# Kernel optimization log

Measured on AMD Instinct MI355X. Metric: run time of the kernel, lower is better.

Reference implementation:

```python
import math
import jax, jax.numpy as jnp
from jax import lax

D_MODEL = 2048
BATCH = 4
SEQ = 8192
DEPTH = 4
DEC_BATCH = 32
DEC_SEQ = 16

CHUNK = 64
N_MIXERS = 2
N_SSD_LAYERS = (DEPTH + 1) // 2
N_MLSTM_LAYERS = DEPTH // 2
CONV_W = 4
SSD_INNER = 2 * D_MODEL
SSD_HEADDIM = 64
SSD_HEADS = SSD_INNER // SSD_HEADDIM
SSD_GROUPS = 8
SSD_HPG = SSD_HEADS // SSD_GROUPS
SSD_DSTATE = 128
SSD_CONV_DIM = SSD_INNER + 2 * SSD_GROUPS * SSD_DSTATE
SSD_PROJ = SSD_INNER + SSD_CONV_DIM + SSD_HEADS
ML_INNER = 2 * D_MODEL
ML_HEADS = 8
ML_HEADDIM = ML_INNER // ML_HEADS
ML_PROJ = 3 * ML_INNER + 2 * ML_HEADS
DEEPNORM_ALPHA = (2 * DEPTH) ** 0.25
DEEPNORM_BETA = (8 * DEPTH) ** -0.25
LN_EPS = 1e-5
RMS_EPS = 1e-6


def layer_norm(x, g, b):
    xf = x.astype(jnp.float32)
    mu = jnp.mean(xf, axis=-1, keepdims=True)
    var = jnp.mean(jnp.square(xf - mu), axis=-1, keepdims=True)
    return ((xf - mu) * lax.rsqrt(var + LN_EPS) * g + b).astype(x.dtype)


def causal_conv(u, conv_state, w, b):
    T = u.shape[1]
    up = jnp.concatenate([conv_state.astype(u.dtype), u], axis=1)
    y = b + up[:, 0:T] * w[0]
    for k in range(1, CONV_W):
        y = y + up[:, k:k + T] * w[k]
    return y, up[:, -(CONV_W - 1):]


def to_chunks(a, L):
    B, T = a.shape[0], a.shape[1]
    return jnp.moveaxis(a.reshape((B, T // L, L) + a.shape[2:]), 1, 0)


def from_chunks(a):
    a = jnp.moveaxis(a, 0, 1)
    return a.reshape((a.shape[0], a.shape[1] * a.shape[2]) + a.shape[3:])


def ssd_scan(x, dt, A, Bm, Cm, h0):
    T = x.shape[1]
    L = min(CHUNK, T)
    causal = jnp.tril(jnp.ones((L, L), dtype=bool))

    def step(h, inp):
        xc, dtc, Bc, Cc = inp
        cum = jnp.cumsum(dtc * A, axis=1)
        seg = cum[:, :, None] - cum[:, None, :]
        decay = jnp.exp(jnp.where(causal[None, :, :, None, None], seg, -jnp.inf))
        cb = jnp.einsum('btgn,bsgn->btsg', Cc, Bc)
        w = cb[..., None] * decay * dtc[:, None]
        y = jnp.einsum('btsgh,bsghp->btghp', w, xc)
        y = y + jnp.einsum('btgn,bghpn->btghp', Cc, h) * jnp.exp(cum)[..., None]
        tail = jnp.exp(cum[:, -1:] - cum) * dtc
        h = h * jnp.exp(cum[:, -1])[..., None, None] + jnp.einsum(
            'bsghp,bsgn->bghpn', xc * tail[..., None], Bc)
        return h, y

    hT, ys = lax.scan(step, h0, (to_chunks(x, L), to_chunks(dt, L), to_chunks(Bm, L), to_chunks(Cm, L)))
    return from_chunks(ys), hT


def mlstm_scan(q, k, v, li, lf, C0, n0, m0):
    T = q.shape[1]
    L = min(CHUNK, T)
    causal = jnp.tril(jnp.ones((L, L), dtype=bool))

    def step(carry, inp):
        C, n, m = carry
        qc, kc, vc, lic, lfc = inp
        b = jnp.cumsum(lfc, axis=1)
        dmat = b[:, :, None] - b[:, None, :] + lic[:, None]
        dmat = jnp.where(causal[None, :, :, None], dmat, -jnp.inf)
        inter = b + m[:, None]
        m_t = jnp.maximum(inter, jnp.max(dmat, axis=2))
        s = jnp.einsum('bthd,bshd->btsh', qc, kc) * jnp.exp(dmat - m_t[:, :, None])
        g = jnp.exp(inter - m_t)
        num = jnp.einsum('btsh,bshd->bthd', s, vc) + g[..., None] * jnp.einsum('bthk,bhkv->bthv', qc, C)
        den = jnp.sum(s, axis=2) + g * jnp.einsum('bthk,bhk->bth', qc, n)
        h = num / jnp.maximum(jnp.abs(den), jnp.exp(-m_t))[..., None]
        m_new = m_t[:, -1]
        tail = jnp.exp(b[:, -1:] - b + lic - m_new[:, None])
        dec = jnp.exp(b[:, -1] + m - m_new)
        kt = kc * tail[..., None]
        C = dec[..., None, None] * C + jnp.einsum('bshk,bshv->bhkv', kt, vc)
        n = dec[..., None] * n + jnp.sum(kt, axis=1)
        return (C, n, m_new), h

    (CT, nT, mT), hs = lax.scan(step, (C0, n0, m0),
                                (to_chunks(q, L), to_chunks(k, L), to_chunks(v, L),
                                 to_chunks(li, L), to_chunks(lf, L)))
    return from_chunks(hs), CT, nT, mT


def ssd_mixer(x, conv_state, h0, w_in, conv_w, conv_b, dt_bias, A_log, D, norm_w, w_out):
    Bsz, T = x.shape[0], x.shape[1]
    proj = x @ w_in
    z = proj[..., :SSD_INNER]
    xBC = proj[..., SSD_INNER:SSD_INNER + SSD_CONV_DIM]
    dt_raw = proj[..., SSD_INNER + SSD_CONV_DIM:]
    xBC, new_conv = causal_conv(xBC, conv_state, conv_w, conv_b)
    xBC = jax.nn.silu(xBC).astype(jnp.float32)
    xs = xBC[..., :SSD_INNER].reshape(Bsz, T, SSD_GROUPS, SSD_HPG, SSD_HEADDIM)
    Bm = xBC[..., SSD_INNER:SSD_INNER + SSD_GROUPS * SSD_DSTATE].reshape(Bsz, T, SSD_GROUPS, SSD_DSTATE)
    Cm = xBC[..., SSD_INNER + SSD_GROUPS * SSD_DSTATE:].reshape(Bsz, T, SSD_GROUPS, SSD_DSTATE)
    dt = jax.nn.softplus(dt_raw.astype(jnp.float32) + dt_bias).reshape(Bsz, T, SSD_GROUPS, SSD_HPG)
    A = -jnp.exp(A_log.astype(jnp.float32)).reshape(SSD_GROUPS, SSD_HPG)
    h0 = h0.astype(jnp.float32).reshape(Bsz, SSD_GROUPS, SSD_HPG, SSD_HEADDIM, SSD_DSTATE)
    y, hT = ssd_scan(xs, dt, A, Bm, Cm, h0)
    y = y + D.astype(jnp.float32).reshape(SSD_GROUPS, SSD_HPG)[:, :, None] * xs
    y = y.reshape(Bsz, T, SSD_GROUPS, -1) * jax.nn.silu(z.astype(jnp.float32)).reshape(Bsz, T, SSD_GROUPS, -1)
    y = y * lax.rsqrt(jnp.mean(jnp.square(y), axis=-1, keepdims=True) + RMS_EPS)
    y = y.reshape(Bsz, T, SSD_INNER) * norm_w
    out = y.astype(x.dtype) @ w_out
    return out, new_conv, hT.reshape(Bsz, SSD_HEADS, SSD_HEADDIM, SSD_DSTATE)


def mlstm_mixer(x, conv_state, C0, n0, m0, w_in, conv_w, conv_b, w_q, w_k, w_v, b_i, b_f, norm_w, skip, w_out):
    Bsz, T = x.shape[0], x.shape[1]
    proj = x @ w_in
    xm = proj[..., :ML_INNER]
    z = proj[..., ML_INNER:2 * ML_INNER]
    o_pre = proj[..., 2 * ML_INNER:3 * ML_INNER]
    gi = proj[..., 3 * ML_INNER:3 * ML_INNER + ML_HEADS]
    gf = proj[..., 3 * ML_INNER + ML_HEADS:]
    xc, new_conv = causal_conv(xm, conv_state, conv_w, conv_b)
    xc = jax.nn.silu(xc).astype(jnp.float32).reshape(Bsz, T, ML_HEADS, ML_HEADDIM)
    xmh = xm.astype(jnp.float32).reshape(Bsz, T, ML_HEADS, ML_HEADDIM)
    q = jnp.einsum('bthd,hde->bthe', xc, w_q) * (ML_HEADDIM ** -0.5)
    k = jnp.einsum('bthd,hde->bthe', xc, w_k)
    v = jnp.einsum('bthd,hde->bthe', xmh, w_v)
    li = gi.astype(jnp.float32) + b_i
    lf = jax.nn.log_sigmoid(gf.astype(jnp.float32) + b_f)
    h, CT, nT, mT = mlstm_scan(q, k, v, li, lf, C0.astype(jnp.float32),
                               n0.astype(jnp.float32), m0.astype(jnp.float32))
    mu = jnp.mean(h, axis=-1, keepdims=True)
    var = jnp.mean(jnp.square(h - mu), axis=-1, keepdims=True)
    hn = (h - mu) * lax.rsqrt(var + LN_EPS) * norm_w
    o = jax.nn.sigmoid(o_pre.astype(jnp.float32)).reshape(Bsz, T, ML_HEADS, ML_HEADDIM)
    hcell = (o * hn).reshape(Bsz, T, ML_INNER) + skip * xc.reshape(Bsz, T, ML_INNER)
    y = hcell * jax.nn.silu(z.astype(jnp.float32))
    out = y.astype(x.dtype) @ w_out
    return out, new_conv, CT, nT, mT


def trunk(x, states, weights):
    ssd_conv, ssd_h, ml_conv, ml_C, ml_n, ml_m = states
    (ssd_w_in, ssd_conv_w, ssd_conv_b, ssd_dt_bias, ssd_A_log, ssd_D, ssd_norm_w, ssd_w_out,
     ml_w_in, ml_conv_w, ml_conv_b, ml_w_q, ml_w_k, ml_w_v, ml_b_i, ml_b_f, ml_norm_w, ml_skip, ml_w_out,
     ln_g, ln_b) = weights
    o_sc, o_sh, o_mc, o_mC, o_mn, o_mm = [], [], [], [], [], []
    for i in range(DEPTH):
        j = i // N_MIXERS
        if i % N_MIXERS == 0:
            y, c, h = ssd_mixer(x, ssd_conv[j], ssd_h[j], ssd_w_in[j], ssd_conv_w[j], ssd_conv_b[j],
                                ssd_dt_bias[j], ssd_A_log[j], ssd_D[j], ssd_norm_w[j], ssd_w_out[j])
            o_sc.append(c)
            o_sh.append(h)
        else:
            y, c, C, n, m = mlstm_mixer(x, ml_conv[j], ml_C[j], ml_n[j], ml_m[j], ml_w_in[j], ml_conv_w[j],
                                        ml_conv_b[j], ml_w_q[j], ml_w_k[j], ml_w_v[j], ml_b_i[j], ml_b_f[j],
                                        ml_norm_w[j], ml_skip[j], ml_w_out[j])
            o_mc.append(c)
            o_mC.append(C)
            o_mn.append(n)
            o_mm.append(m)
        x = layer_norm(DEEPNORM_ALPHA * x + y, ln_g[i], ln_b[i])
    return (x, jnp.stack(o_sc), jnp.stack(o_sh), jnp.stack(o_mc), jnp.stack(o_mC),
            jnp.stack(o_mn), jnp.stack(o_mm))


def setup_inputs(seed: int = 0) -> dict:
    key = jax.random.key(seed)
    ks = iter(jax.random.split(key, 48))
    f32 = jnp.float32

    def nrm(shape, s):
        return jax.random.normal(next(ks), shape, f32) * s

    NA, NB = N_SSD_LAYERS, N_MLSTM_LAYERS
    dt0 = jnp.exp(jax.random.uniform(next(ks), (NA, SSD_HEADS), f32, math.log(1e-3), math.log(1e-1)))
    b_f = jnp.broadcast_to(jnp.linspace(3.0, 6.0, ML_HEADS, dtype=f32), (NB, ML_HEADS)) + nrm((NB, ML_HEADS), 0.1)
    return {
        "x_prompt": nrm((BATCH, SEQ, D_MODEL), 1.0),
        "x_sample": nrm((DEC_BATCH, DEC_SEQ, D_MODEL), 1.0),
        "state_ssd_conv": nrm((NA, DEC_BATCH, CONV_W - 1, SSD_CONV_DIM), 1.0),
        "state_ssd_h": nrm((NA, DEC_BATCH, SSD_HEADS, SSD_HEADDIM, SSD_DSTATE), 0.1),
        "state_mlstm_conv": nrm((NB, DEC_BATCH, CONV_W - 1, ML_INNER), 1.0),
        "state_mlstm_C": nrm((NB, DEC_BATCH, ML_HEADS, ML_HEADDIM, ML_HEADDIM), 0.1),
        "state_mlstm_n": nrm((NB, DEC_BATCH, ML_HEADS, ML_HEADDIM), 0.1),
        "state_mlstm_m": nrm((NB, DEC_BATCH, ML_HEADS), 1.0),
        "ssd_w_in": nrm((NA, D_MODEL, SSD_PROJ), D_MODEL ** -0.5),
        "ssd_conv_w": nrm((NA, CONV_W, SSD_CONV_DIM), CONV_W ** -0.5),
        "ssd_conv_b": nrm((NA, SSD_CONV_DIM), 0.01),
        "ssd_dt_bias": dt0 + jnp.log(-jnp.expm1(-dt0)),
        "ssd_A_log": jnp.log(jax.random.uniform(next(ks), (NA, SSD_HEADS), f32, 1.0, 16.0)),
        "ssd_D": 1.0 + nrm((NA, SSD_HEADS), 0.1),
        "ssd_norm_w": 1.0 + nrm((NA, SSD_INNER), 0.02),
        "ssd_w_out": nrm((NA, SSD_INNER, D_MODEL), SSD_INNER ** -0.5 * DEEPNORM_BETA),
# ... rest of the reference not shown
```

## Files before the change

kernel.hip:

```cpp
#include <hip/hip_runtime.h>
#include <cstdio>
#include <cstdint>

#ifndef MK_ONE_LAUNCH
#define MK_ONE_LAUNCH 1
#endif

namespace pg8 {
#define PG8_LAS __attribute__((address_space(3)))
typedef unsigned short bf16_t;
typedef short bf16x8 __attribute__((ext_vector_type(8)));
typedef float f32x4 __attribute__((ext_vector_type(4)));
typedef unsigned u32x4 __attribute__((ext_vector_type(4)));
typedef unsigned u32x2 __attribute__((ext_vector_type(2)));
constexpr int BM = 256, BK = 64, HALF = 128, HTB = HALF * BK * 2  , STAGE_BYTES = 8 * HTB, NXCD = 8, WGM = 8;

__host__ __device__ __forceinline__ int lds_byte(int r, int c) { const int st = (r >> 4) * 2 + (c >> 5), rr = r & 15, cc = c & 31, ob = rr * 64 + cc * 2; return st * 1024 + (ob ^ (((ob >> 9) & 1) << 5)); }
__host__ __device__ __forceinline__ void stage_rc(int b, int& R, int& C) { const int st = b / 1024, sb = b % 1024, swz = sb ^ (((sb >> 9) & 1) << 5); R = (st >> 1) * 16 + swz / 64; C = (st & 1) * 32 + (swz % 64) / 2; }
__host__ __device__ __forceinline__ int perm32(int rho) { const int n = rho >> 4, i = rho & 15; return 8 * (i >> 2) + 4 * n + (i & 3); }

struct Unit { int pm, pn, kq; };
struct Gemm { const bf16_t* A; const bf16_t* Bt; int lda; int K; int hshift; };

struct StaticOrder {
// ... 437 lines not shown
}

typedef short bf16x8 __attribute__((ext_vector_type(8)));
typedef short v4s __attribute__((ext_vector_type(4)));
__device__ __forceinline__ bf16x8 lds_tr_frag(LAS unsigned char* img, int stride, int krow0, int q, int colbyte) {
    const v4s lo = __builtin_amdgcn_ds_read_tr16_b64_v4i16((LAS v4s*)(img + (krow0 + q) * stride + colbyte));
    const v4s hi = __builtin_amdgcn_ds_read_tr16_b64_v4i16((LAS v4s*)(img + (krow0 + 4 + q) * stride + colbyte));
    return (bf16x8){lo[0], lo[1], lo[2], lo[3], hi[0], hi[1], hi[2], hi[3]};
}
__device__ __forceinline__ void ml_gate_scalars(const float* GATES, int r0, int Lv, int hd, float bi, float bfv, int lane, float& b, float& a, float& pm) {
    float lf = 0.f, li = -1e30f;
    if (lane < Lv) { const float* gp = GATES + (size_t)(r0 + lane) * 16; li = gp[hd] + bi; lf = logsigmoid_f(gp[8 + hd] + bfv); }
    b = wave_scan_add(lf);
    a = li - b; pm = wave_scan_max(a);
}
template <int C> __device__ __forceinline__ void conv_pass(const bf16* raw, bf16* outp, const float* cw, const float* cb, const float* st_in, float* so_p, float* so_s, size_t gtid, size_t NGT) {
    constexpr int NCH = C / 8, NBLK = M / 16;
    for (size_t it = gtid; it < (size_t)NBLK * NCH; it += NGT) {
        const int rb = (int)(it / NCH), c0 = (int)(it % NCH) * 8;
        int s, t0; if (rb < M_P / 16) { s = rb >> 9; t0 = (rb & 511) * 16; } else { s = NB_P + (rb - M_P / 16); t0 = 0; }
        const int row0 = rb * 16;
        const bool lastblk = (s >= NB_P) || ((rb & 511) == 511);
        v4u rw[16];
#pragma unroll
        for (int r = 0; r < 16; ++r) rw[r] = *(const v4u*)(raw + (size_t)(row0 + r) * C + c0);
        float h0[8], h1[8], h2[8];
        if (t0 > 0) { const v4u a = *(const v4u*)(raw + (size_t)(row0 - 3) * C + c0), b = *(const v4u*)(raw + (size_t)(row0 - 2) * C + c0), c = *(const v4u*)(raw + (size_t)(row0 - 1) * C + c0);
            h0[0] = bflo(a.x); h0[1] = bfhi(a.x); h0[2] = bflo(a.y); h0[3] = bfhi(a.y); h0[4] = bflo(a.z); h0[5] = bfhi(a.z); h0[6] = bflo(a.w); h0[7] = bfhi(a.w);
            h1[0] = bflo(b.x); h1[1] = bfhi(b.x); h1[2] = bflo(b.y); h1[3] = bfhi(b.y); h1[4] = bflo(b.z); h1[5] = bfhi(b.z); h1[6] = bflo(b.w); h1[7] = bfhi(b.w);
            h2[0] = bflo(c.x); h2[1] = bfhi(c.x); h2[2] = bflo(c.y); h2[3] = bfhi(c.y); h2[4] = bflo(c.z); h2[5] = bfhi(c.z); h2[6] = bflo(c.w); h2[7] = bfhi(c.w);
        } else if (s >= NB_P) { const float* sp = st_in + (size_t)(s - NB_P) * 3 * C + c0;
#pragma unroll
            for (int e = 0; e < 8; ++e) { h0[e] = sp[e]; h1[e] = sp[C + e]; h2[e] = sp[2 * C + e]; }
        } else {
#pragma unroll
            for (int e = 0; e < 8; ++e) { h0[e] = 0.f; h1[e] = 0.f; h2[e] = 0.f; } }
        float w0[8], w1[8], w2[8], w3[8], bb[8];
#pragma unroll
        for (int e = 0; e < 8; ++e) { w0[e] = cw[c0 + e]; w1[e] = cw[C + c0 + e]; w2[e] = cw[2 * C + c0 + e]; w3[e] = cw[3 * C + c0 + e]; bb[e] = cb[c0 + e]; }
#pragma unroll
        for (int r = 0; r < 16; ++r) {
            const v4u w = rw[r]; const float x[8] = {bflo(w.x), bfhi(w.x), bflo(w.y), bfhi(w.y), bflo(w.z), bfhi(w.z), bflo(w.w), bfhi(w.w)};
            float y[8];
#pragma unroll
            for (int e = 0; e < 8; ++e) { y[e] = silu_f(bb[e] + w0[e] * h0[e] + w1[e] * h1[e] + w2[e] * h2[e] + w3[e] * x[e]); h0[e] = h1[e]; h1[e] = h2[e]; h2[e] = x[e]; }
            v4u o; o.x = pk2(y[0], y[1]); o.y = pk2(y[2], y[3]); o.z = pk2(y[4], y[5]); o.w = pk2(y[6], y[7]);
            *(v4u*)(outp + (size_t)(row0 + r) * C + c0) = o;
        }
        if (lastblk) { float* so = (s < NB_P ? so_p + (size_t)s * 3 * C : so_s + (size_t)(s - NB_P) * 3 * C) + c0;
#pragma unroll
            for (int e = 0; e < 8; ++e) { so[e] = h0[e]; so[C + e] = h1[e]; so[2 * C + e] = h2[e]; } }
    }
}
struct Args { const float* in[29]; float* out; unsigned char* ws; int ph_lo, ph_hi; };

__device__ __forceinline__ int stream_T(int s) { return s < NB_P ? T_P : T_S; }
__device__ __forceinline__ int stream_row0(int s) { return s < NB_P ? s * T_P : M_P + (s - NB_P) * T_S; }

__global__ void __launch_bounds__(NWAVES * 64, 2) mk_fwd(Args args) {
    extern __shared__ __attribute__((aligned(16))) unsigned char lds_raw[];
    LAS unsigned char* lds = (LAS unsigned char*)lds_raw;
    volatile LAS unsigned* MISC = (volatile LAS unsigned*)(lds + MISC_OFF);
    const int G = gridDim.x, bx = blockIdx.x;
    const int wave0 = __builtin_amdgcn_readfirstlane((int)threadIdx.x >> 6);
    const int NGW = G * NWAVES; const size_t NGT = (size_t)G * (NWAVES * 64);
#define SITE_VARS() int lane__; asm volatile("v_mbcnt_lo_u32_b32 %0, -1, 0\n\tv_mbcnt_hi_u32_b32 %0, -1, %0" : "=v"(lane__)); int tid_ = wave0 * 64 + lane__; asm volatile("" : "+v"(tid_)); const int tid = tid_, lane = tid & 63, wave = __builtin_amdgcn_readfirstlane(tid >> 6); \
    const int gw = bx * NWAVES + wave; const size_t gtid = (size_t)bx * (NWAVES * 64) + tid; (void)lane; (void)gw; (void)gtid
    unsigned char* ws0 = args.ws; unsigned char* ws = ws0;
    unsigned* ctl = (unsigned*)(ws + WS_CTL);
    float* out0 = args.out; float* out = out0; (void)out;

    for (int u = threadIdx.x; u < (LDS_BYTES - RING_BYTES) / 4; u += NWAVES * 64) ((LAS unsigned*)(lds + RING_BYTES))[u] = 0u;
    __syncthreads();
#if MK_ONE_LAUNCH
    XcdBarrier bar = xcd_barrier_post(ctl + CW_BAR, MISC + 8);
#define GRID_BAR() do { int lane__; asm volatile("v_mbcnt_lo_u32_b32 %0, -1, 0\n\tv_mbcnt_hi_u32_b32 %0, -1, %0" : "=v"(lane__)); xcd_barrier(bar, wave0 == 0 && lane__ == 0); } while (0)
#else
#define GRID_BAR() do { } while (0)
#endif
    const int lo = args.ph_lo, hi = args.ph_hi;
#define IN(k) (lo <= (k) && (k) < hi)
#define SEAM(a, b) do { if (IN(a) && IN(b)) GRID_BAR(); } while (0)

    const float* x_prompt = args.in[0]; const float* x_sample = args.in[1];
    const float* st_sconv = args.in[2]; const float* st_sh = args.in[3]; const float* st_mconv = args.in[4];
    const float* st_mC = args.in[5]; const float* st_mn = args.in[6]; const float* st_mm = args.in[7];
    bf16* XB = (bf16*)(ws + WS_XB);

    if (IN(0)) {
        SITE_VARS();
        LAS float* scr = (LAS float*)(lds + wave * 16384);
        constexpr int I_SIN = 32 * (SSD_NPAD / 32), I_SOUT = 64 * 64, I_MIN = 32 * (ML_NPAD / 32), I_H = 8 * 16, I_MOUT = 64 * 64;
        constexpr int PER_L = I_SIN + I_SOUT + I_MIN + 3 * 8 * I_H + I_MOUT;
        for (int it = gw; it < 2 * PER_L; it += NGW) {
            const int j = it / PER_L; int r = it % PER_L;
            if (r < I_SIN) { const int nbn = SSD_NPAD / 32; transpose_item(args.in[8] + (size_t)j * DM * SSD_PROJ, SSD_PROJ, SSD_PROJ, DM, (bf16*)(ws + WS_WSSD_IN) + (size_t)j * SSD_NPAD * DM, r / nbn, r % nbn, scr, lane); continue; } r -= I_SIN;
            if (r < I_SOUT) { transpose_item(args.in[15] + (size_t)j * SSD_INNER * DM, DM, DM, SSD_INNER, (bf16*)(ws + WS_WSSD_OUT) + (size_t)j * DM * SSD_INNER, r / 64, r % 64, scr, lane); continue; } r -= I_SOUT;
            if (r < I_MIN) { const int nbn = ML_NPAD / 32; transpose_item(args.in[16] + (size_t)j * DM * ML_PROJ, ML_PROJ, ML_PROJ, DM, (bf16*)(ws + WS_WML_IN) + (size_t)j * ML_NPAD * DM, r / nbn, r % nbn, scr, lane); continue; } r -= I_MIN;
            if (r < 3 * 8 * I_H) { const int which = r / (8 * I_H), rr = r % (8 * I_H), head = rr / I_H, it2 = rr % I_H;
                const float* W = args.in[19 + which] + ((size_t)(j * 8 + head) * 512) * 512;
                bf16* WT = which == 2 ? (bf16*)(ws + WS_WML_V) + ((size_t)j * 4096 + head * 512) * 512
                                      : (bf16*)(ws + WS_WML_QK) + ((size_t)j * 8192 + head * 1024 + which * 512) * 512;
                transpose_item(W, 512, 512, 512, WT, it2 / 16, it2 % 16, scr, lane); continue; } r -= 3 * 8 * I_H;
            transpose_item(args.in[26] + (size_t)j * ML_INNER * DM, DM, DM, ML_INNER, (bf16*)(ws + WS_WML_OUT) + (size_t)j * DM * ML_INNER, r / 64, r % 64, scr, lane);
        }
        for (size_t i = gtid; i < (size_t)M * DM / 8; i += NGT) {
            const size_t e = i * 8;
            const float* src = e < (size_t)M_P * DM ? x_prompt + e : x_sample + (e - (size_t)M_P * DM);
            const f32x4 a = *(const f32x4*)src, b = *(const f32x4*)(src + 4);
            v4u o; o.x = pk2(a[0], a[1]); o.y = pk2(a[2], a[3]); o.z = pk2(b[0], b[1]); o.w = pk2(b[2], b[3]);
            *(v4u*)(XB + e) = o;
        }
    }
    SEAM(0, 1);

    for (int jp = 0; jp < 2; ++jp) {
        {
            const int li = 2 * jp, pb = 1 + 8 * li, j = jp;
            size_t lo_ = 0; asm volatile("" : "+s"(lo_)); unsigned char* ws = ws0 + lo_; float* out = out0 + lo_;
            bf16* Z = (bf16*)(ws + WS_S_Z); bf16* XBC = (bf16*)(ws + WS_S_XBC); bf16* Y = (bf16*)(ws + WS_S_Y); bf16* XBCC = (bf16*)(ws + WS_S_XBCC); float* DT = (float*)(ws + WS_S_DT); bf16* VPRE = (bf16*)(ws + WS_S_VPRE); float* SLAB = (float*)(ws + WS_S_VPRE + 136 * MiB);
            const float* conv_w = args.in[9] + (size_t)j * 4 * SSD_CONVD; const float* conv_b = args.in[10] + (size_t)j * SSD_CONVD;
            if (IN(pb + 0)) {
                SITE_VARS();
                pg8::Gemm g{XB, (const bf16*)(ws + WS_WSSD_IN) + (size_t)j * SSD_NPAD * DM, DM, DM, -1};
                pg8::StaticOrder S; S.init(NPANEL, SSD_NPAD / 256, G, bx);
                EpiSsdIn E{Z, XBC, DT};
                pg8::gemm_phase<EpiSsdIn, pg8::StaticOrder, PG8_ALIGN, PG8_SP2>(lds, g, S, E, tid);
            }
            SEAM(pb + 0, pb + 1);
            if (IN(pb + 1)) {
                SITE_VARS();
                conv_pass<SSD_CONVD>(XBC, XBCC, conv_w, conv_b, st_sconv + (size_t)j * NB_S * 3 * SSD_CONVD, out + O_P_SCONV + (size_t)j * NB_P * 3 * SSD_CONVD, out + O_S_SCONV + (size_t)j * NB_S * 3 * SSD_CONVD, gtid, NGT);
            }
            SEAM(pb + 1, pb + 2);
            if (IN(pb + 2)) {
                SITE_VARS();
                const float* dt_bias = args.in[11] + j * 64; const float* A_log = args.in[12] + j * 64; const float* Dp = args.in[13] + j * 64;
                const int g4 = lane >> 4, l15 = lane & 15, q4 = l15 >> 2, p4 = lane & 3;
                LAS unsigned char* Xi = lds + SX_OFF; LAS unsigned char* XSi = lds + SXS_OFF; LAS unsigned char* Bi = lds + SB_OFF; LAS unsigned char* Ci = lds + SC_OFF;
                LAS unsigned char* Hi = lds + SH_OFF; LAS unsigned char* Wi = lds + SW_OFF;
                LAS float* cumS = (LAS float*)(lds + SS_OFF); LAS float* dtS = cumS + 64; LAS float* tailS = cumS + 128; LAS float* ecumS = cumS + 192;
                for (int u = bx; u < NSTREAM * SSD_NH; u += G) {
                    const int s = u >> 6, hd = u & 63, grp = hd >> 3;
                    const int T = stream_T(s), row0 = stream_row0(s), Lv = T < 64 ? T : 64, nch = T < 64 ? 1 : T / 64;
                    const float Aneg = -__expf(A_log[hd]), dtb = dt_bias[hd], Dh = Dp[hd];
                    f32x4 st[4];
                    if (s < NB_P) {
#pragma unroll
                        for (int pt = 0; pt < 4; ++pt) st[pt] = (f32x4){0.f, 0.f, 0.f, 0.f};
                    } else {
#pragma unroll
                        for (int pt = 0; pt < 4; ++pt) st[pt] = *(const f32x4*)(st_sh + (((size_t)(j * NB_S + (s - NB_P)) * SSD_NH + hd) * SSD_HD + pt * 16 + l15) * SSD_DS + wave * 16 + 4 * g4);
                    }
                    v4u xr, br[2], cr[2]; float dtr;
#define SSD_LOADS(cn) do { const char* xb_ = (const char*)(XBCC + ((size_t)row0 + (size_t)(cn) * 64) * SSD_CONVD + hd * 64); const char* db_ = (const char*)(DT + ((size_t)row0 + (size_t)(cn) * 64) * 64 + hd); \
    xr = *(const v4u*)(xb_ + xo_u); if ((tid >> 3) >= Lv) xr = (v4u){0u, 0u, 0u, 0u}; \
    br[0] = *(const v4u*)(xb_ + bo_u0); cr[0] = *(const v4u*)(xb_ + bo_u0 + 2048); br[1] = *(const v4u*)(xb_ + bo_u1); cr[1] = *(const v4u*)(xb_ + bo_u1 + 2048); \
    if ((tid >> 4) >= Lv) { br[0] = (v4u){0u, 0u, 0u, 0u}; cr[0] = (v4u){0u, 0u, 0u, 0u}; } if ((tid >> 4) + 32 >= Lv) { br[1] = (v4u){0u, 0u, 0u, 0u}; cr[1] = (v4u){0u, 0u, 0u, 0u}; } \
    dtr = *(const float*)(db_ + do_u); } while (0)
                    const unsigned xo_u = (unsigned)(((tid >> 3) < Lv ? (tid >> 3) : Lv - 1) * SSD_CONVD + (tid & 7) * 8) * 2u;
                    const unsigned bo_u0 = (unsigned)(((tid >> 4) < Lv ? (tid >> 4) : Lv - 1) * SSD_CONVD + 4096 - hd * 64 + grp * 128 + (tid & 15) * 8) * 2u;
                    const unsigned bo_u1 = (unsigned)(((tid >> 4) + 32 < Lv ? (tid >> 4) + 32 : Lv - 1) * SSD_CONVD + 4096 - hd * 64 + grp * 128 + (tid & 15) * 8) * 2u;
                    const unsigned do_u = (unsigned)((lane < Lv ? lane : Lv - 1) * 64) * 4u;
                    SSD_LOADS(0);
                    for (int c = 0; c < nch; ++c) {
                        const int r0 = row0 + c * 64;
                        if (wave == 0) {
                            float dtv = 0.f; if (lane < Lv) dtv = softplus_f(dtr + dtb);
                            const float cs = wave_scan_add(dtv * Aneg);
                            const float c63 = RDLANE(cs, 63);
                            cumS[lane] = cs * 1.44269504f; dtS[lane] = cs * 1.44269504f - __builtin_amdgcn_logf(dtv); tailS[lane] = __expf(c63 - cs) * dtv; ecumS[lane] = __expf(cs);
                            if (lane == 0) cumS[256] = __expf(c63);
                        }
                        __syncthreads();
                        { const int t = tid >> 3, c8 = (tid & 7) * 8; *(LAS v4u*)(Xi + t * ST64 + c8 * 2) = xr;
                          const float tl = tailS[t]; v4u o;
                          o.x = pk2(bflo(xr.x) * tl, bfhi(xr.x) * tl); o.y = pk2(bflo(xr.y) * tl, bfhi(xr.y) * tl); o.z = pk2(bflo(xr.z) * tl, bfhi(xr.z) * tl); o.w = pk2(bflo(xr.w) * tl, bfhi(xr.w) * tl);
                          *(LAS v4u*)(XSi + t * ST64 + c8 * 2) = o; }
#pragma unroll
                        for (int i = 0; i < 2; ++i) { const int e = tid + 512 * i, t = e >> 4, c8 = (e & 15) * 8; *(LAS v4u*)(Bi + t * ST128 + c8 * 2) = br[i]; *(LAS v4u*)(Ci + t * ST128 + c8 * 2) = cr[i]; }
#pragma unroll
                        for (int pt = 0; pt < 4; ++pt) { v2u w; w.x = pk2(st[pt][0], st[pt][1]); w.y = pk2(st[pt][2], st[pt][3]); *(LAS v2u*)(Hi + (pt * 16 + l15) * ST128 + (wave * 16 + 4 * g4) * 2) = w; }
                        __syncthreads();
                        SSD_LOADS(c + 1 < nch ? c + 1 : nch - 1);
                        {
                            const int si = wave >> 1;
                            bf16x8 af[4];
#pragma unroll
                            for (int kk = 0; kk < 4; ++kk) af[kk] = *(const LAS bf16x8*)(Bi + (si * 16 + l15) * ST128 + (kk * 32 + 8 * g4) * 2);
                            const f32x4 g_s = *(const LAS f32x4*)(dtS + si * 16 + 4 * g4);
#pragma unroll
                            for (int tj = 0; tj < 2; ++tj) {
                                const int ti = 2 * (wave & 1) + tj, t = ti * 16 + l15;
                                v2u w; w.x = 0u; w.y = 0u;
                                if (si <= ti) {
                                    f32x4 d = (f32x4){0.f, 0.f, 0.f, 0.f};
#pragma unroll
                                    for (int kk = 0; kk < 4; ++kk) { const bf16x8 bfr = *(const LAS bf16x8*)(Ci + t * ST128 + (kk * 32 + 8 * g4) * 2); d = __builtin_amdgcn_mfma_f32_16x16x32_bf16(af[kk], bfr, d, 0, 0, 0); }
                                    const float cum_t = cumS[t]; float wv[4];
#pragma unroll
                                    for (int r = 0; r < 4; ++r) wv[r] = d[r] * __builtin_amdgcn_exp2f(cum_t - g_s[r]);
                                    if (si == ti) {
#pragma unroll
                                        for (int r = 0; r < 4; ++r) { float w_ = wv[r]; asm volatile("" : "+v"(w_)); wv[r] = (4 * g4 + r <= l15) ? w_ : 0.f; } }
                                    w.x = pk2(wv[0], wv[1]); w.y = pk2(wv[2], wv[3]);
                                }
                                *(LAS v2u*)(Wi + t * ST64 + (si * 16 + 4 * g4) * 2) = w;
                            }
                        }
                        __syncthreads();
                        {
                            const int ti = wave >> 1, t = ti * 16 + l15;
                            bf16x8 cf[4], wf[2];
#pragma unroll
                            for (int kk = 0; kk < 4; ++kk) cf[kk] = *(const LAS bf16x8*)(Ci + t * ST128 + (kk * 32 + 8 * g4) * 2);
#pragma unroll
                            for (int ks = 0; ks < 2; ++ks) wf[ks] = *(const LAS bf16x8*)(Wi + t * ST64 + (ks * 32 + 8 * g4) * 2);
                            const float ec = ecumS[t];
#pragma unroll
                            for (int pj = 0; pj < 2; ++pj) {
                                const int pt = 2 * (wave & 1) + pj;
                                f32x4 d = (f32x4){0.f, 0.f, 0.f, 0.f};
#pragma unroll
                                for (int kk = 0; kk < 4; ++kk) { const bf16x8 hf = *(const LAS bf16x8*)(Hi + (pt * 16 + l15) * ST128 + (kk * 32 + 8 * g4) * 2); d = __builtin_amdgcn_mfma_f32_16x16x32_bf16(hf, cf[kk], d, 0, 0, 0); }
                                d = d * ec;
#pragma unroll
                                for (int ks = 0; ks < 2; ++ks) { if (ks == 0 || ti >= 2) { const bf16x8 xf = lds_tr_frag(Xi, ST64, ks * 32 + 8 * g4, q4, (pt * 16 + 4 * p4) * 2); d = __builtin_amdgcn_mfma_f32_16x16x32_bf16(xf, wf[ks], d, 0, 0, 0); } }
                                const v2u xw = *(const LAS v2u*)(Xi + t * ST64 + (pt * 16 + 4 * g4) * 2);
                                d[0] += Dh * bflo(xw.x); d[1] += Dh * bfhi(xw.x); d[2] += Dh * bflo(xw.y); d[3] += Dh * bfhi(xw.y);
                                if (t < Lv) { v2u o; o.x = pk2(d[0], d[1]); o.y = pk2(d[2], d[3]); *(v2u*)(Y + (size_t)(r0 + t) * SSD_INNER + hd * 64 + pt * 16 + 4 * g4) = o; }
                            }
                        }
                        {
                            const float dec = cumS[256];
                            bf16x8 bf2[2];
#pragma unroll
                            for (int ks = 0; ks < 2; ++ks) bf2[ks] = lds_tr_frag(Bi, ST128, ks * 32 + 8 * g4, q4, (wave * 16 + 4 * p4) * 2);
#pragma unroll
                            for (int pt = 0; pt < 4; ++pt) { st[pt] = st[pt] * dec;
#pragma unroll
                                for (int ks = 0; ks < 2; ++ks) { const bf16x8 xf = lds_tr_frag(XSi, ST64, ks * 32 + 8 * g4, q4, (pt * 16 + 4 * p4) * 2); st[pt] = __builtin_amdgcn_mfma_f32_16x16x32_bf16(bf2[ks], xf, st[pt], 0, 0, 0); } }
                        }
                        __syncthreads();
                    }
                    {
                        float* ho = s < NB_P ? out + O_P_SH + ((size_t)(j * NB_P + s) * SSD_NH + hd) * SSD_HD * SSD_DS : out + O_S_SH + ((size_t)(j * NB_S + (s - NB_P)) * SSD_NH + hd) * SSD_HD * SSD_DS;
#pragma unroll
                        for (int pt = 0; pt < 4; ++pt) *(f32x4*)(ho + (size_t)(pt * 16 + l15) * SSD_DS + wave * 16 + 4 * g4) = st[pt];
                    }
                }
            }
            SEAM(pb + 2, pb + 3);
            if (IN(pb + 3)) {
                SITE_VARS();
                const float* norm_w = args.in[14] + (size_t)j * SSD_INNER;
                for (int row = gw; row < M; row += NGW) {
                    const size_t off0 = (size_t)row * SSD_INNER + lane * 8;
                    v4u yw[8], zw[8];
#pragma unroll
                    for (int grp = 0; grp < 8; ++grp) { yw[grp] = *(const v4u*)(Y + off0 + grp * 512); zw[grp] = *(const v4u*)(Z + off0 + grp * 512); }
#pragma unroll
                    for (int grp = 0; grp < 8; ++grp) {
                        float v[8];
                        v[0] = bflo(yw[grp].x) * silu_f(bflo(zw[grp].x)); v[1] = bfhi(yw[grp].x) * silu_f(bfhi(zw[grp].x)); v[2] = bflo(yw[grp].y) * silu_f(bflo(zw[grp].y)); v[3] = bfhi(yw[grp].y) * silu_f(bfhi(zw[grp].y));
                        v[4] = bflo(yw[grp].z) * silu_f(bflo(zw[grp].z)); v[5] = bfhi(yw[grp].z) * silu_f(bfhi(zw[grp].z)); v[6] = bflo(yw[grp].w) * silu_f(bflo(zw[grp].w)); v[7] = bfhi(yw[grp].w) * silu_f(bfhi(zw[grp].w));
                        float ss = 0.f;
#pragma unroll
                        for (int i = 0; i < 8; ++i) ss += v[i] * v[i];
                        const float r = rsqrtf(wave_sum(ss) * (1.f / 512.f) + RMS_EPS);
                        const f32x4 n0 = *(const f32x4*)(norm_w + grp * 512 + lane * 8), n1 = *(const f32x4*)(norm_w + grp * 512 + lane * 8 + 4);
                        v4u o; o.x = pk2(v[0] * r * n0[0], v[1] * r * n0[1]); o.y = pk2(v[2] * r * n0[2], v[3] * r * n0[3]); o.z = pk2(v[4] * r * n1[0], v[5] * r * n1[1]); o.w = pk2(v[6] * r * n1[2], v[7] * r * n1[3]);
                        *(v4u*)(Y + off0 + grp * 512) = o;
                    }
                }
            }
            SEAM(pb + 3, pb + 4);
            if (IN(pb + 4)) {
                SITE_VARS();
                pg8::Gemm g{Y, (const bf16*)(ws + WS_WSSD_OUT) + (size_t)j * DM * SSD_INNER, SSD_INNER, SSD_INNER, -1};
                pg8::SplitTailOrder S; S.init(M_P / 256, DM / 256, M_S / 256, G, bx, WGM_OUT);
                EpiResid E{XB, VPRE, DN_ALPHA, SLAB};
                pg8::gemm_phase<EpiResid, pg8::SplitTailOrder, PG8_ALIGN, PG8_SP2, true>(lds, g, S, E, tid);
            }
            SEAM(pb + 4, pb + 5);
            if (IN(pb + 5)) {
                SITE_VARS();
                const float* lg = args.in[27] + (size_t)li * DM; const float* lb = args.in[28] + (size_t)li * DM;
                for (int row = gw; row < M; row += NGW) {
                    const v4u* vr = (const v4u*)(VPRE + (size_t)row * DM) + lane;
                    const v4u* XBV = (const v4u*)XB;
                    float v[32]; float sm = 0.f;
#pragma unroll
                    for (int q = 0; q < 4; ++q) { v4u w = vr[64 * q]; if (row >= M_P) w = (XBV + (size_t)row * (DM / 8) + lane)[64 * q]; v[8 * q + 0] = bflo(w.x); v[8 * q + 1] = bfhi(w.x); v[8 * q + 2] = bflo(w.y); v[8 * q + 3] = bfhi(w.y); v[8 * q + 4] = bflo(w.z); v[8 * q + 5] = bfhi(w.z); v[8 * q + 6] = bflo(w.w); v[8 * q + 7] = bfhi(w.w); }
                    if (row >= M_P) {
#pragma unroll
                        for (int i = 0; i < 32; ++i) v[i] *= DN_ALPHA;
#pragma unroll
                        for (int kq = 0; kq < 4; ++kq)
#pragma unroll
                            for (int q = 0; q < 4; ++q) { const float* sp = SLAB + ((size_t)kq * M_S + (row - M_P)) * DM + 8 * (lane + 64 * q); const f32x4 s0 = *(const f32x4*)sp, s1 = *(const f32x4*)(sp + 4);
                                v[8 * q + 0] += s0[0]; v[8 * q + 1] += s0[1]; v[8 * q + 2] += s0[2]; v[8 * q + 3] += s0[3]; v[8 * q + 4] += s1[0]; v[8 * q + 5] += s1[1]; v[8 * q + 6] += s1[2]; v[8 * q + 7] += s1[3]; }
                    }
#pragma unroll
                    for (int i = 0; i < 32; ++i) sm += v[i];
                    const float mean = wave_sum(sm) * (1.f / DM); float s2 = 0.f;
#pragma unroll
                    for (int i = 0; i < 32; ++i) { v[i] -= mean; s2 += v[i] * v[i]; }
                    const float rstd = rsqrtf(wave_sum(s2) * (1.f / DM) + LN_EPS);
#pragma unroll
                    for (int q = 0; q < 4; ++q) { const int c = 8 * (lane + 64 * q); const f32x4 g0 = *(const f32x4*)(lg + c), g1 = *(const f32x4*)(lg + c + 4), b0 = *(const f32x4*)(lb + c), b1 = *(const f32x4*)(lb + c + 4);
                        f32x4 o0, o1;
#pragma unroll
                        for (int e = 0; e < 4; ++e) { o0[e] = v[8 * q + e] * rstd * g0[e] + b0[e]; o1[e] = v[8 * q + 4 + e] * rstd * g1[e] + b1[e]; }
                        v4u w; w.x = pk2(o0[0], o0[1]); w.y = pk2(o0[2], o0[3]); w.z = pk2(o1[0], o1[1]); w.w = pk2(o1[2], o1[3]); *(v4u*)(XB + (size_t)row * DM + c) = w; }
                }
            }
            SEAM(pb + 5, pb + 8);
        }
        {
            const int li = 2 * jp + 1, pb = 1 + 8 * li, j = jp;
            size_t lo_ = 0; asm volatile("" : "+s"(lo_)); unsigned char* ws = ws0 + lo_; float* out = out0 + lo_;
            bf16* XM = (bf16*)(ws + WS_M_XM); bf16* Q = (bf16*)(ws + WS_M_Q); bf16* YG = (bf16*)(ws + WS_M_YG); bf16* Z = (bf16*)(ws + WS_M_Z); bf16* O = (bf16*)(ws + WS_M_O);
            bf16* XC = (bf16*)(ws + WS_M_XC); bf16* Kb = (bf16*)(ws + WS_M_K); bf16* Vb = (bf16*)(ws + WS_M_V); bf16* H = (bf16*)(ws + WS_M_H);
            float* GATES = (float*)(ws + WS_M_GATES); bf16* VPRE = (bf16*)(ws + WS_M_VPRE); float* SLAB = (float*)(ws + WS_M_VPRE + 136 * MiB);
            bf16* Sg = (bf16*)(ws + WS_M_S); float* TOK = (float*)(ws + WS_M_TOK); float* CHK = (float*)(ws + WS_M_CHK); float* CHP = (float*)(ws + WS_M_CHP); float* MPREV = (float*)(ws + WS_M_CHK + 768 * 1024);
            if (IN(pb + 0)) {
                SITE_VARS();
                pg8::Gemm g{XB, (const bf16*)(ws + WS_WML_IN) + (size_t)j * ML_NPAD * DM, DM, DM, -1};
                pg8::StaticOrder S; S.init(NPANEL, ML_NPAD / 256, G, bx);
                static_assert(WS_M_Z - WS_M_XM == ACT_U && WS_M_O - WS_M_Z == ACT_U, "XM | Z | O equally spaced");
                EpiMlIn E{XM, ACT_U / 2, GATES};
                pg8::gemm_phase<EpiMlIn, pg8::StaticOrder, PG8_ALIGN, PG8_SP2>(lds, g, S, E, tid);
            }
            SEAM(pb + 0, pb + 1);
            if (IN(pb + 1)) {
                SITE_VARS();
                const float* conv_w = args.in[17] + (size_t)j * 4 * ML_INNER; const float* conv_b = args.in[18] + (size_t)j * ML_INNER;
                conv_pass<ML_INNER>(XM, XC, conv_w, conv_b, st_mconv + (size_t)j * NB_S * 3 * ML_INNER, out + O_P_MCONV + (size_t)j * NB_P * 3 * ML_INNER, out + O_S_MCONV + (size_t)j * NB_S * 3 * ML_INNER, gtid, NGT);
                { const float* b_i = args.in[22] + j * 8; const float* b_f = args.in[23] + j * 8;
                  for (int it = gw; it < ML_NCHUNK * ML_NH; it += NGW) { const int ci = it >> 3, hd = it & 7; const int r0 = ci < 512 ? ci * 64 : M_P + (ci - 512) * 16, Lv = ci < 512 ? 64 : 16;
                      float b, a, pm; ml_gate_scalars(GATES, r0, Lv, hd, b_i[hd], b_f[hd], lane, b, a, pm);
                      if (lane == 63) { CHP[(ci * 8 + hd) * 2] = b; CHP[(ci * 8 + hd) * 2 + 1] = pm; } } }
                __syncthreads();
                pg8::Gemm g{XM, (const bf16*)(ws + WS_WML_V) + (size_t)j * 4096 * 512, ML_INNER, 512, 1};
                pg8::StaticOrder S; S.init(NPANEL, 16, G, bx, WGM_HEAD);
                EpiHead<0> E{Vb, nullptr, 1.f};
                pg8::gemm_phase<EpiHead<0>, pg8::StaticOrder, PG8_ALIGN, PG8_SP2>(lds, g, S, E, tid);
            }
            SEAM(pb + 1, pb + 2);
            if (IN(pb + 2)) {
                SITE_VARS();
                if (gw < NB_P * ML_NH) {
                    const int s = gw >> 3, hd = gw & 7;
                    const float blo = CHP[((s * 128 + lane) * 8 + hd) * 2], plo = CHP[((s * 128 + lane) * 8 + hd) * 2 + 1], bhi = CHP[((s * 128 + 64 + lane) * 8 + hd) * 2], phi = CHP[((s * 128 + 64 + lane) * 8 + hd) * 2 + 1];
                    float m = 0.f, mlo = 0.f, mhi = 0.f;
                    for (int cc = 0; cc < 128; ++cc) { if (cc < 64) { if (lane == cc) mlo = m; } else { if (lane == cc - 64) mhi = m; }
                        const float bb = RDLANE(cc < 64 ? blo : bhi, cc & 63), pp = RDLANE(cc < 64 ? plo : phi, cc & 63); m = bb + fmaxf(m, pp); }
                    MPREV[(s * 128 + lane) * 8 + hd] = mlo; MPREV[(s * 128 + 64 + lane) * 8 + hd] = mhi;
                }
                pg8::Gemm g{XC, (const bf16*)(ws + WS_WML_QK) + (size_t)j * 8192 * 512, ML_INNER, 512, 2};
                pg8::StaticOrder S; S.init(NPANEL, 32, G, bx, WGM_HEAD);
                EpiHead<1> E{Q, Kb, ML_QSCALE};
                pg8::gemm_phase<EpiHead<1>, pg8::StaticOrder, PG8_ALIGN, PG8_SP2>(lds, g, S, E, tid);
            }
            SEAM(pb + 2, pb + 3);
            if (IN(pb + 3)) {
                SITE_VARS();
                const int g4 = lane >> 4, l15 = lane & 15;
                const float* b_i = args.in[22] + j * 8; const float* b_f = args.in[23] + j * 8;
                LAS unsigned char* Qi = lds; LAS unsigned char* Ki = lds + 66560;
                LAS float* eS = (LAS float*)(lds + 133120); LAS float* aS = eS + 64; LAS float* denP = eS + 128;
                for (int u = bx; u < ML_NCHUNK * ML_NH; u += G) {
                    const int ci = u >> 3, hd = u & 7;
                    const int r0 = ci < 512 ? ci * 64 : M_P + (ci - 512) * 16, Lv = ci < 512 ? 64 : 16;
#pragma unroll
                    for (int i = 0; i < 8; ++i) { const int e = tid + 512 * i, t = e >> 6, c8 = (e & 63) * 8; v4u qv = (v4u){0u, 0u, 0u, 0u}, kv = (v4u){0u, 0u, 0u, 0u};
                        if (t < Lv) { qv = *(const v4u*)(Q + (size_t)(r0 + t) * ML_INNER + hd * 512 + c8); kv = *(const v4u*)(Kb + (size_t)(r0 + t) * ML_INNER + hd * 512 + c8); }
                        *(LAS v4u*)(Qi + t * 1040 + c8 * 2) = qv; *(LAS v4u*)(Ki + t * 1040 + c8 * 2) = kv; }
                    float gT = 0.f, emT = 1.f, tailT = 0.f;
                    if (wave == 0) {
                        float b, a, pm; ml_gate_scalars(GATES, r0, Lv, hd, b_i[hd], b_f[hd], lane, b, a, pm);
                        float mprev;
                        if (ci < 512) { mprev = MPREV[ci * 8 + hd];
                        } else mprev = st_mm[(size_t)(j * NB_S + (ci - 512)) * ML_NH + hd];
                        const float mt = b + fmaxf(mprev, pm);
                        const float b63 = RDLANE(b, 63), mnew = RDLANE(mt, 63);
                        eS[lane] = b - mt; aS[lane] = a;
// ... 635 lines not shown
```

Measured before the change: 12.69 ms.

## Double-buffer SSD chunk scalars and compute next chunk's scan ahead on wave 4

```diff
diff --git a/kernel.hip b/kernel.hip
--- a/kernel.hip
+++ b/kernel.hip
@@ -613,29 +613,28 @@
 #pragma unroll
                         for (int pt = 0; pt < 4; ++pt) st[pt] = *(const f32x4*)(st_sh + (((size_t)(j * NB_S + (s - NB_P)) * SSD_NH + hd) * SSD_HD + pt * 16 + l15) * SSD_DS + wave * 16 + 4 * g4);
                     }
-                    v4u xr, br[2], cr[2]; float dtr;
-#define SSD_LOADS(cn) do { const char* xb_ = (const char*)(XBCC + ((size_t)row0 + (size_t)(cn) * 64) * SSD_CONVD + hd * 64); const char* db_ = (const char*)(DT + ((size_t)row0 + (size_t)(cn) * 64) * 64 + hd); \
+                    v4u xr, br[2], cr[2];
+#define SSD_LOADS(cn) do { const char* xb_ = (const char*)(XBCC + ((size_t)row0 + (size_t)(cn) * 64) * SSD_CONVD + hd * 64); \
     xr = *(const v4u*)(xb_ + xo_u); if ((tid >> 3) >= Lv) xr = (v4u){0u, 0u, 0u, 0u}; \
     br[0] = *(const v4u*)(xb_ + bo_u0); cr[0] = *(const v4u*)(xb_ + bo_u0 + 2048); br[1] = *(const v4u*)(xb_ + bo_u1); cr[1] = *(const v4u*)(xb_ + bo_u1 + 2048); \
     if ((tid >> 4) >= Lv) { br[0] = (v4u){0u, 0u, 0u, 0u}; cr[0] = (v4u){0u, 0u, 0u, 0u}; } if ((tid >> 4) + 32 >= Lv) { br[1] = (v4u){0u, 0u, 0u, 0u}; cr[1] = (v4u){0u, 0u, 0u, 0u}; } \
-    dtr = *(const float*)(db_ + do_u); } while (0)
+    } while (0)
+#define SSD_DTLOAD(cn) (*(const float*)((const char*)(DT + ((size_t)row0 + (size_t)(cn) * 64) * 64 + hd) + do_u))
+#define SSD_SCALARS(bufp, dtrv) do { float dtv_ = 0.f; if (lane < Lv) dtv_ = softplus_f((dtrv) + dtb); const float cs_ = wave_scan_add(dtv_ * Aneg); const float c63_ = RDLANE(cs_, 63); LAS float* sb_ = (bufp); \
+    sb_[lane] = cs_ * 1.44269504f; sb_[64 + lane] = cs_ * 1.44269504f - __builtin_amdgcn_logf(dtv_); sb_[128 + lane] = __expf(c63_ - cs_) * dtv_; sb_[192 + lane] = __expf(cs_); if (lane == 0) sb_[256] = __expf(c63_); } while (0)
                     const unsigned xo_u = (unsigned)(((tid >> 3) < Lv ? (tid >> 3) : Lv - 1) * SSD_CONVD + (tid & 7) * 8) * 2u;
                     const unsigned bo_u0 = (unsigned)(((tid >> 4) < Lv ? (tid >> 4) : Lv - 1) * SSD_CONVD + 4096 - hd * 64 + grp * 128 + (tid & 15) * 8) * 2u;
                     const unsigned bo_u1 = (unsigned)(((tid >> 4) + 32 < Lv ? (tid >> 4) + 32 : Lv - 1) * SSD_CONVD + 4096 - hd * 64 + grp * 128 + (tid & 15) * 8) * 2u;
                     const unsigned do_u = (unsigned)((lane < Lv ? lane : Lv - 1) * 64) * 4u;
                     SSD_LOADS(0);
+                    float dtn = 0.f;
+                    if (wave == 4) { const float dt0_ = SSD_DTLOAD(0); dtn = SSD_DTLOAD(nch > 1 ? 1 : 0); SSD_SCALARS(cumS, dt0_); }
+                    __syncthreads();
                     for (int c = 0; c < nch; ++c) {
                         const int r0 = row0 + c * 64;
-                        if (wave == 0) {
-                            float dtv = 0.f; if (lane < Lv) dtv = softplus_f(dtr + dtb);
-                            const float cs = wave_scan_add(dtv * Aneg);
-                            const float c63 = RDLANE(cs, 63);
-                            cumS[lane] = cs * 1.44269504f; dtS[lane] = cs * 1.44269504f - __builtin_amdgcn_logf(dtv); tailS[lane] = __expf(c63 - cs) * dtv; ecumS[lane] = __expf(cs);
-                            if (lane == 0) cumS[256] = __expf(c63);
-                        }
-                        __syncthreads();
+                        LAS float* cumC = cumS + (c & 1) * 320; LAS float* dtC = cumC + 64; LAS float* tailC = cumC + 128; LAS float* ecumC = cumC + 192;
                         { const int t = tid >> 3, c8 = (tid & 7) * 8; *(LAS v4u*)(Xi + t * ST64 + c8 * 2) = xr;
-                          const float tl = tailS[t]; v4u o;
+                          const float tl = tailC[t]; v4u o;
                           o.x = pk2(bflo(xr.x) * tl, bfhi(xr.x) * tl); o.y = pk2(bflo(xr.y) * tl, bfhi(xr.y) * tl); o.z = pk2(bflo(xr.z) * tl, bfhi(xr.z) * tl); o.w = pk2(bflo(xr.w) * tl, bfhi(xr.w) * tl);
                           *(LAS v4u*)(XSi + t * ST64 + c8 * 2) = o; }
 #pragma unroll
@@ -644,12 +643,13 @@
                         for (int pt = 0; pt < 4; ++pt) { v2u w; w.x = pk2(st[pt][0], st[pt][1]); w.y = pk2(st[pt][2], st[pt][3]); *(LAS v2u*)(Hi + (pt * 16 + l15) * ST128 + (wave * 16 + 4 * g4) * 2) = w; }
                         __syncthreads();
                         SSD_LOADS(c + 1 < nch ? c + 1 : nch - 1);
+                        if (wave == 4) { SSD_SCALARS(cumS + ((c + 1) & 1) * 320, dtn); dtn = SSD_DTLOAD(c + 2 < nch ? c + 2 : nch - 1); }
                         {
                             const int si = wave >> 1;
                             bf16x8 af[4];
 #pragma unroll
                             for (int kk = 0; kk < 4; ++kk) af[kk] = *(const LAS bf16x8*)(Bi + (si * 16 + l15) * ST128 + (kk * 32 + 8 * g4) * 2);
-                            const f32x4 g_s = *(const LAS f32x4*)(dtS + si * 16 + 4 * g4);
+                            const f32x4 g_s = *(const LAS f32x4*)(dtC + si * 16 + 4 * g4);
 #pragma unroll
                             for (int tj = 0; tj < 2; ++tj) {
                                 const int ti = 2 * (wave & 1) + tj, t = ti * 16 + l15;
@@ -658,7 +658,7 @@
                                     f32x4 d = (f32x4){0.f, 0.f, 0.f, 0.f};
 #pragma unroll
                                     for (int kk = 0; kk < 4; ++kk) { const bf16x8 bfr = *(const LAS bf16x8*)(Ci + t * ST128 + (kk * 32 + 8 * g4) * 2); d = __builtin_amdgcn_mfma_f32_16x16x32_bf16(af[kk], bfr, d, 0, 0, 0); }
-                                    const float cum_t = cumS[t]; float wv[4];
+                                    const float cum_t = cumC[t]; float wv[4];
 #pragma unroll
                                     for (int r = 0; r < 4; ++r) wv[r] = d[r] * __builtin_amdgcn_exp2f(cum_t - g_s[r]);
                                     if (si == ti) {
@@ -677,7 +677,7 @@
                             for (int kk = 0; kk < 4; ++kk) cf[kk] = *(const LAS bf16x8*)(Ci + t * ST128 + (kk * 32 + 8 * g4) * 2);
 #pragma unroll
                             for (int ks = 0; ks < 2; ++ks) wf[ks] = *(const LAS bf16x8*)(Wi + t * ST64 + (ks * 32 + 8 * g4) * 2);
-                            const float ec = ecumS[t];
+                            const float ec = ecumC[t];
 #pragma unroll
                             for (int pj = 0; pj < 2; ++pj) {
                                 const int pt = 2 * (wave & 1) + pj;
@@ -693,7 +693,7 @@
                             }
                         }
                         {
-                            const float dec = cumS[256];
+                            const float dec = cumC[256];
                             bf16x8 bf2[2];
 #pragma unroll
                             for (int ks = 0; ks < 2; ++ks) bf2[ks] = lds_tr_frag(Bi, ST128, ks * 32 + 8 * g4, q4, (wave * 16 + 4 * p4) * 2);
```

Measured after the change: 12.62 ms. About the same (-0.5%).
